# Kernel optimization log

Measured on AMD Instinct MI355X. Metric: run time of the kernel, lower is better.

Reference implementation:

```python
"""Hybrid bidirectional encoder trunk (2 layers) with parallel head groups, applied to two request groups with shared weights.

Each layer: adaLN-modulated RMSNorm -> one combined input projection whose columns are split among
  A) multi-scale centred pooling mixer (4 channel groups, windows 2/4/8/16),
  B) LongNet-style dilated sliding-window attention (8 heads, patterns (128,1),(512,4),(2048,16), partial rotary),
  C) chunked gMLP spatial gating (4 head groups, 128x128 position-mixing matrices),
-> concatenation -> one output projection -> gated residual; then adaLN-modulated RMSNorm -> squared-ReLU MLP -> gated residual.
Final RMSNorm.

Inputs:  x_prompt (BATCH, SEQ, D_MODEL), x_sample (DEC_BATCH, DEC_SEQ, D_MODEL),
         c_prompt (BATCH, D_MODEL), c_sample (DEC_BATCH, D_MODEL), weights stacked over DEPTH.
Outputs: (y_prompt (BATCH, SEQ, D_MODEL), y_sample (DEC_BATCH, DEC_SEQ, D_MODEL)).
"""
import jax, jax.numpy as jnp
from jax import lax

D_MODEL = 1024
BATCH = 2
SEQ = 16384
DEPTH = 2
DEC_BATCH = 8
DEC_SEQ = 8192

HEAD_DIM = 64
POOL_WINDOWS = (2, 4, 8, 16)
POOL_GROUPS = len(POOL_WINDOWS)
POOL_WIDTH = D_MODEL // 4
POOL_GROUP_DIM = POOL_WIDTH // POOL_GROUPS
ATTN_WIDTH = D_MODEL // 2
ATTN_HEADS = ATTN_WIDTH // HEAD_DIM
DILATED_PATTERNS = ((128, 1), (512, 4), (2048, 16))
ROT_DIM = HEAD_DIM // 4
ROPE_THETA = 500000.0
SGU_WIDTH = D_MODEL // 4
SGU_GROUPS = 4
SGU_GROUP_DIM = SGU_WIDTH // SGU_GROUPS
SGU_CHUNK = 128
MIX_WIDTH = POOL_WIDTH + ATTN_WIDTH + SGU_WIDTH
PROJ_WIDTH = POOL_WIDTH + 3 * ATTN_WIDTH + 2 * SGU_WIDTH
D_FF = 4 * D_MODEL
N_MOD = 6
EPS = 1e-6
MASK_VALUE = -1e30


def rms_norm(x, g):
    xf = x.astype(jnp.float32)
    y = xf * lax.rsqrt(jnp.mean(xf * xf, axis=-1, keepdims=True) + EPS)
    return (y * g.astype(jnp.float32)).astype(x.dtype)


def pool_mixer(h, pool_w, pool_scale):
    """h (B,S,POOL_WIDTH): centred window mean minus token, per-group linear map, per-channel scale."""
    B, S, _ = h.shape
    hf = h.astype(jnp.float32).reshape(B, S, POOL_GROUPS, POOL_GROUP_DIM)
    cs = jnp.concatenate([jnp.zeros((B, 1, POOL_GROUPS, POOL_GROUP_DIM), jnp.float32),
                          jnp.cumsum(hf, axis=1)], axis=1)
    pos = jnp.arange(S)
    outs = []
    for g, win in enumerate(POOL_WINDOWS):
        lo = jnp.clip(pos - win // 2, 0, S)
        hi = jnp.clip(pos + win // 2, 0, S)
        win_sum = cs[:, hi, g] - cs[:, lo, g]
        cnt = (hi - lo).astype(jnp.float32)[None, :, None]
        outs.append(win_sum / cnt - hf[:, :, g])
    p = jnp.stack(outs, axis=2).astype(h.dtype)
    y = jnp.einsum('bsgc,gcd->bsgd', p, pool_w).reshape(B, S, POOL_WIDTH)
    return y * pool_scale


def partial_rotary(x, pos):
    """x (B,S,H,dh); rotate the first ROT_DIM dims of each head."""
    inv_freq = ROPE_THETA ** (-jnp.arange(0, ROT_DIM, 2, dtype=jnp.float32) / ROT_DIM)
    ang = pos.astype(jnp.float32)[:, None] * inv_freq[None, :]
    cos = jnp.cos(ang)[None, :, None, :]
    sin = jnp.sin(ang)[None, :, None, :]
    xf = x.astype(jnp.float32)
    x1 = xf[..., :ROT_DIM // 2]
    x2 = xf[..., ROT_DIM // 2:ROT_DIM]
    out = jnp.concatenate([x1 * cos - x2 * sin, x2 * cos + x1 * sin, xf[..., ROT_DIM:]], axis=-1)
    return out.astype(x.dtype)


def band_attention(q, k, v, half):
    """Banded attention |i-j| <= half over (N,L,H,dh) using query blocks of size `half`
    and keys from the previous, current and next block. Returns normalised output,
    row max and softmax denominator (all float32)."""
    N, L, H, dh = q.shape
    blk = half
    nb = -(-L // blk)
    Lp = nb * blk
    qb = jnp.pad(q, ((0, 0), (0, Lp - L), (0, 0), (0, 0))).reshape(N, nb, blk, H, dh)

    def neighbourhood(t):
        tb = jnp.pad(t, ((0, 0), (blk, Lp - L + blk), (0, 0), (0, 0))).reshape(N, nb + 2, blk, H, dh)
        return jnp.concatenate([tb[:, :-2], tb[:, 1:-1], tb[:, 2:]], axis=2)

    kb = neighbourhood(k)
    vb = neighbourhood(v)
    qpos = jnp.arange(Lp).reshape(nb, blk)
    kpos = jnp.arange(nb)[:, None] * blk - blk + jnp.arange(3 * blk)[None, :]
    valid = ((jnp.abs(qpos[:, :, None] - kpos[:, None, :]) <= half)
             & (kpos[:, None, :] >= 0) & (kpos[:, None, :] < L))
    s = jnp.einsum('nbqhd,nbkhd->nbhqk', qb, kb).astype(jnp.float32) * (dh ** -0.5)
    s = jnp.where(valid[None, :, None], s, MASK_VALUE)
    m = jnp.max(s, axis=-1)
    p = jnp.exp(s - m[..., None])
    l = jnp.sum(p, axis=-1)
    o = jnp.einsum('nbhqk,nbkhd->nbqhd', p, vb.astype(jnp.float32))
    o = o / jnp.transpose(l, (0, 1, 3, 2))[..., None]
    o = o.reshape(N, Lp, H, dh)[:, :L]
    m = jnp.transpose(m, (0, 1, 3, 2)).reshape(N, Lp, H)[:, :L]
    l = jnp.transpose(l, (0, 1, 3, 2)).reshape(N, Lp, H)[:, :L]
    return o, m, l


def dilated_attention(q, k, v):
    """LongNet mixture of dilations, bidirectional: for each (window, d) each query attends to
    offsets k*d, |k*d| <= window/2 (itself included); keys gathered by stride via residue folding.
    Pattern outputs combined weighted by their softmax denominators. q,k,v (B,S,H,dh)."""
    B, S, H, dh = q.shape
    outs, ms, ls = [], [], []
    for win, d in DILATED_PATTERNS:
        half = win // (2 * d)
        Ld = S // d

        def fold(t):
            return t.reshape(B, Ld, d, H, dh).transpose(0, 2, 1, 3, 4).reshape(B * d, Ld, H, dh)

        o, m, l = band_attention(fold(q), fold(k), fold(v), half)
        outs.append(o.reshape(B, d, Ld, H, dh).transpose(0, 2, 1, 3, 4).reshape(B, S, H, dh))
        ms.append(m.reshape(B, d, Ld, H).transpose(0, 2, 1, 3).reshape(B, S, H))
        ls.append(l.reshape(B, d, Ld, H).transpose(0, 2, 1, 3).reshape(B, S, H))
    m_all = jnp.stack(ms)
    wts = jnp.stack(ls) * jnp.exp(m_all - jnp.max(m_all, axis=0, keepdims=True))
    o = jnp.sum(wts[..., None] * jnp.stack(outs), axis=0) / jnp.sum(wts, axis=0)[..., None]
    return o


def spatial_gating(z, sgu_w, sgu_b):
    """z (B,S,2*SGU_WIDTH): u * (W_s norm(v) + b) within chunks of SGU_CHUNK positions, per head group."""
    B, S, _ = z.shape
    u, v = z[..., :SGU_WIDTH], z[..., SGU_WIDTH:]
    vf = v.astype(jnp.float32).reshape(B, S // SGU_CHUNK, SGU_CHUNK, SGU_GROUPS, SGU_GROUP_DIM)
    mu = jnp.mean(vf, axis=-1, keepdims=True)
    var = jnp.mean(jnp.square(vf - mu), axis=-1, keepdims=True)
    vn = ((vf - mu) * lax.rsqrt(var + EPS)).astype(z.dtype)
    vm = jnp.einsum('gpq,bnqgc->bnpgc', sgu_w, vn) + jnp.transpose(sgu_b)[None, None, :, :, None]
    return u * vm.reshape(B, S, SGU_WIDTH)


def mixer(h, w_in, pool_w, pool_scale, sgu_w, sgu_b, w_out):
    B, S, _ = h.shape
    z = h @ w_in
    o1 = POOL_WIDTH
    o2 = o1 + ATTN_WIDTH
    o3 = o2 + ATTN_WIDTH
    o4 = o3 + ATTN_WIDTH
    za, zq, zk, zv, zc = z[..., :o1], z[..., o1:o2], z[..., o2:o3], z[..., o3:o4], z[..., o4:]
    ya = pool_mixer(za, pool_w, pool_scale)
    pos = jnp.arange(S)
    q = partial_rotary(zq.reshape(B, S, ATTN_HEADS, HEAD_DIM), pos)
    k = partial_rotary(zk.reshape(B, S, ATTN_HEADS, HEAD_DIM), pos)
    v = zv.reshape(B, S, ATTN_HEADS, HEAD_DIM)
    yb = dilated_attention(q, k, v).astype(h.dtype).reshape(B, S, ATTN_WIDTH)
    yc = spatial_gating(jax.nn.gelu(zc), sgu_w, sgu_b)
    return jnp.concatenate([ya, yb, yc], axis=-1) @ w_out


def trunk(x, c, w_ada, b_ada, g_mix, g_mlp, w_in, pool_w, pool_scale, sgu_w, sgu_b,
          w_out, w_up, w_down, g_final):
    c_act = jax.nn.silu(c)
    for l in range(DEPTH):
        mod = (c_act @ w_ada[l] + b_ada[l])[:, None, :]
        sh1, sc1, gt1, sh2, sc2, gt2 = jnp.split(mod, N_MOD, axis=-1)
        h = rms_norm(x, g_mix[l]) * (1 + sc1) + sh1
        x = x + gt1 * mixer(h, w_in[l], pool_w[l], pool_scale[l], sgu_w[l], sgu_b[l], w_out[l])
        h = rms_norm(x, g_mlp[l]) * (1 + sc2) + sh2
        x = x + gt2 * (jnp.square(jax.nn.relu(h @ w_up[l])) @ w_down[l])
    return rms_norm(x, g_final)


def setup_inputs(seed: int = 0) -> dict:
    key = jax.random.key(seed)
    ks = jax.random.split(key, 20)
    f32 = jnp.float32
    nrm = lambda k, shape, s: jax.random.normal(k, shape, f32) * s
    return {
        "x_prompt": nrm(ks[0], (BATCH, SEQ, D_MODEL), 1.0),
        "x_sample": nrm(ks[1], (DEC_BATCH, DEC_SEQ, D_MODEL), 1.0),
        "c_prompt": nrm(ks[2], (BATCH, D_MODEL), 1.0),
        "c_sample": nrm(ks[3], (DEC_BATCH, D_MODEL), 1.0),
        "w_ada": nrm(ks[4], (DEPTH, D_MODEL, N_MOD * D_MODEL), 0.5 * D_MODEL ** -0.5),
        "b_ada": nrm(ks[5], (DEPTH, N_MOD * D_MODEL), 0.02),
        "g_mix": 1.0 + nrm(ks[6], (DEPTH, D_MODEL), 0.02),
        "g_mlp": 1.0 + nrm(ks[7], (DEPTH, D_MODEL), 0.02),
        "w_in": nrm(ks[8], (DEPTH, D_MODEL, PROJ_WIDTH), D_MODEL ** -0.5),
        "pool_w": nrm(ks[9], (DEPTH, POOL_GROUPS, POOL_GROUP_DIM, POOL_GROUP_DIM), POOL_GROUP_DIM ** -0.5),
        "pool_scale": 1.0 + nrm(ks[10], (DEPTH, POOL_WIDTH), 0.02),
        "sgu_w": nrm(ks[11], (DEPTH, SGU_GROUPS, SGU_CHUNK, SGU_CHUNK), SGU_CHUNK ** -0.5),
        "sgu_b": 1.0 + nrm(ks[12], (DEPTH, SGU_GROUPS, SGU_CHUNK), 0.02),
        "w_out": nrm(ks[13], (DEPTH, MIX_WIDTH, D_MODEL), MIX_WIDTH ** -0.5),
        "w_up": nrm(ks[14], (DEPTH, D_MODEL, D_FF), D_MODEL ** -0.5),
        "w_down": nrm(ks[15], (DEPTH, D_FF, D_MODEL), D_FF ** -0.5),
        "g_final": 1.0 + nrm(ks[16], (D_MODEL,), 0.02),
    }


def reference(x_prompt, x_sample, c_prompt, c_sample, w_ada, b_ada, g_mix, g_mlp, w_in, pool_w,
              pool_scale, sgu_w, sgu_b, w_out, w_up, w_down, g_final):
    y_prompt = trunk(x_prompt, c_prompt, w_ada, b_ada, g_mix, g_mlp, w_in, pool_w, pool_scale,
                     sgu_w, sgu_b, w_out, w_up, w_down, g_final)
    y_sample = trunk(x_sample, c_sample, w_ada, b_ada, g_mix, g_mlp, w_in, pool_w, pool_scale,
                     sgu_w, sgu_b, w_out, w_up, w_down, g_final)
    return (y_prompt, y_sample)
```

## Files before the change

kernel.hip:

```cpp
#include <hip/hip_runtime.h>
#include <hip/hip_cooperative_groups.h>
#include <cstdio>
#include <cstdint>
namespace cg = cooperative_groups;
__device__ __forceinline__ int opaque_tid() { int t = threadIdx.x; asm volatile("" : "+v"(t)); return t; }
namespace pg8 {
#define PG8_LAS __attribute__((address_space(3)))
typedef unsigned short bf16_t;
typedef short bf16x8 __attribute__((ext_vector_type(8)));
typedef float f32x4 __attribute__((ext_vector_type(4)));
typedef unsigned u32x4 __attribute__((ext_vector_type(4)));
constexpr int BM = 256, BK = 64, HALF = 128, HTB = HALF * BK * 2  , STAGE_BYTES = 8 * HTB, NXCD = 8, WGM = 8;

__host__ __device__ __forceinline__ int lds_byte(int r, int c) { const int st = (r >> 4) * 2 + (c >> 5), rr = r & 15, cc = c & 31, ob = rr * 64 + cc * 2; return st * 1024 + (ob ^ (((ob >> 9) & 1) << 5)); }
__host__ __device__ __forceinline__ void stage_rc(int b, int& R, int& C) { const int st = b / 1024, sb = b % 1024, swz = sb ^ (((sb >> 9) & 1) << 5); R = (st >> 1) * 16 + swz / 64; C = (st & 1) * 32 + (swz % 64) / 2; }
__host__ __device__ __forceinline__ int perm32(int rho) { const int n = rho >> 4, i = rho & 15; return 8 * (i >> 2) + 4 * n + (i & 3); }

struct Unit { int pm, pn; };
struct Gemm { const bf16_t* A; const bf16_t* Bt; int M, N, K; };

struct StaticOrder {
    int nM, nN, nwg, G, c, rev;
    __host__ __device__ void init(int M, int N, int G_, int c_, int rev_ = 0) { nM = M / BM; nN = N / BM; nwg = nM * nN; G = G_; c = c_; rev = rev_; }
    __host__ __device__ bool next(int i, Unit& u) const {
// ... 454 lines not shown
    const int per = (TT + NGW - 1) / NGW;
    const int r0 = gw * per, r1 = (r0 + per < TT) ? r0 + per : TT;
    for (int row = r0; row < r1; ++row) {
        float* xr = X + (size_t)row * DM; const bf16_t* hr = H + (size_t)row * DM;
        const float r = 1.0f / sqrtf(rowsq[row] * (1.0f / DM) + EPS);
#pragma unroll
        for (int j = 0; j < 2; ++j) { const u32x4 hv = *(const u32x4*)(hr + 8 * lane + 512 * j);
            *(f32x4*)(xr + 8 * lane + 512 * j) = (f32x4){bf_lo(hv.x), bf_hi(hv.x), bf_lo(hv.y), bf_hi(hv.y)} * r;
            *(f32x4*)(xr + 8 * lane + 512 * j + 4) = (f32x4){bf_lo(hv.z), bf_hi(hv.z), bf_lo(hv.w), bf_hi(hv.w)} * r; }
    }
}

constexpr int KSTR = 144, VSTR = 160, ATT_V_OFF = 256 * KSTR;
struct AttnCur { int qtok, f0, Ld; };
__device__ __forceinline__ void attn_load(const bf16_t* Z, int au, int d, int tid, u32x4 (&kr)[4], u32x4 (&vr)[4], bf16x8 (&qf)[2], AttnCur& c, int& hh) {
    const int lane = tid & 63, w = tid >> 6, fr = lane & 15, fq = lane >> 4;
    const int h = au & 7, blk = au >> 3;
    int b, rb, S; row_info(blk * 128, b, rb, S);
    const int lb = (blk * 128 - rb) >> 7, nfb = S / (128 * d);
    const int rho = lb / nfb, f0 = (lb % nfb) * 128, Ld = S / d;
#pragma unroll
    for (int it = 0; it < 4; ++it) {
        const int idx = tid + NTHR * it, row = idx >> 3, ch = idx & 7, fk = f0 - 64 + row;
        const bool ok = (fk >= 0) && (fk < Ld); const int fkc = ok ? fk : ((fk < 0) ? 0 : Ld - 1);
        const bf16_t* zr = Z + (size_t)(rb + fkc * d + rho) * PROJ + h * 64 + ch * 8;
        u32x4 kv = *(const u32x4*)(zr + 768), vv = *(const u32x4*)(zr + 1280);
        if (!ok) { kv = (u32x4){0u, 0u, 0u, 0u}; vv = (u32x4){0u, 0u, 0u, 0u}; }
        kr[it] = kv; vr[it] = vv;
    }
    c.qtok = rb + (f0 + 16 * w + fr) * d + rho; c.f0 = f0; c.Ld = Ld; hh = h;
#pragma unroll
    for (int kk = 0; kk < 2; ++kk) qf[kk] = *(const bf16x8*)(Z + (size_t)c.qtok * PROJ + 256 + h * 64 + 8 * fq + 32 * kk);
}
template <bool FINAL>
__device__ __forceinline__ void attn_phase1(LAS unsigned char* lds, const bf16_t* Z, int d, bf16_t* OP, f32x2* ML, const bf16_t* OP2, const bf16_t* OP3, const f32x2* ML2, const f32x2* ML3, bf16_t* Y) {
    const int tid = opaque_tid(), lane = tid & 63, w = tid >> 6, fr = lane & 15, fq = lane >> 4, G = gridDim.x;
    constexpr int NU = 6144;
    u32x4 kr[4], vr[4]; bf16x8 qn[2]; AttnCur cn; int hn;
    int au = blockIdx.x;
    if (au >= NU) return;
    attn_load(Z, au, d, tid, kr, vr, qn, cn, hn);
#define ATTN1_USE() asm volatile("" : "+v"(kr[0]), "+v"(kr[1]), "+v"(kr[2]), "+v"(kr[3]), "+v"(vr[0]), "+v"(vr[1]), "+v"(vr[2]), "+v"(vr[3]), "+v"(qn[0]), "+v"(qn[1]))
    ATTN1_USE();
    for (; au < NU; au += G) {
#pragma unroll
        for (int it = 0; it < 4; ++it) { const int idx = tid + NTHR * it, row = idx >> 3, ch = idx & 7;
            *(LAS u32x4*)(lds + row * KSTR + ch * 16) = kr[it]; *(LAS u32x4*)(lds + ATT_V_OFF + row * VSTR + ch * 16) = vr[it]; }
        const AttnCur c = cn; const int h = hn; bf16x8 qf[2] = {qn[0], qn[1]};
        __syncthreads();
        u32x2 o2[4], o3[4]; f32x2 a2, a3;
        if (FINAL) {
            a2 = ML2[(size_t)c.qtok * 8 + h]; a3 = ML3[(size_t)c.qtok * 8 + h];
            const bf16_t* p2 = OP2 + (size_t)c.qtok * 512 + h * 64 + 4 * fq; const bf16_t* p3 = OP3 + (size_t)c.qtok * 512 + h * 64 + 4 * fq;
#pragma unroll
            for (int dd = 0; dd < 4; ++dd) { o2[dd] = *(const u32x2*)(p2 + 16 * dd); o3[dd] = *(const u32x2*)(p3 + 16 * dd); }
        }
        { const int an = (au + G < NU) ? au + G : au; attn_load(Z, an, d, tid, kr, vr, qn, cn, hn); }
        f32x4 st[9];
        {
            bf16x8 kf[18];
#pragma unroll
            for (int t = 0; t < 9; ++t)
#pragma unroll
                for (int kk = 0; kk < 2; ++kk) kf[2 * t + kk] = *(const LAS bf16x8*)(lds + (16 * w + 16 * t + fr) * KSTR + (8 * fq + 32 * kk) * 2);
            asm volatile("s_waitcnt lgkmcnt(0)" ::: "memory");
            __builtin_amdgcn_sched_barrier(0);
// ... 64 lines not shown
            u32x2 pw; pw.x = pk_bf16(st[8][0], st[8][1]); pw.y = pk_bf16(st[8][2], st[8][3]);
            const bf16x4 pf = __builtin_bit_cast(bf16x4, pw);
#pragma unroll
            for (int dd = 0; dd < 4; ++dd) ot[dd] = mfma16(vl8[dd], pf, ot[dd]);
        }
        if (!FINAL) {
            const float inv = 1.0f / lsum;
            bf16_t* op = OP + (size_t)c.qtok * 512 + h * 64 + 4 * fq;
#pragma unroll
            for (int dd = 0; dd < 4; ++dd) { u32x2 o; o.x = pk_bf16(ot[dd][0] * inv, ot[dd][1] * inv); o.y = pk_bf16(ot[dd][2] * inv, ot[dd][3] * inv); *(u32x2*)(op + 16 * dd) = o; }
            if (fq == 0) ML[(size_t)c.qtok * 8 + h] = (f32x2){mx, lsum};
        } else {
            const float M = fmaxf(mx, fmaxf(a2.x, a3.x));
            const float w1 = __builtin_amdgcn_exp2f(mx - M), w2 = a2.y * __builtin_amdgcn_exp2f(a2.x - M), w3 = a3.y * __builtin_amdgcn_exp2f(a3.x - M);
            const float inv = 1.0f / (lsum * w1 + w2 + w3);
            const float c1 = w1 * inv, c2 = w2 * inv, c3 = w3 * inv;
            bf16_t* yp = Y + (size_t)c.qtok * DM + 256 + h * 64 + 4 * fq;
#pragma unroll
            for (int dd = 0; dd < 4; ++dd) {
                const float y0 = ot[dd][0] * c1 + bf_lo(o2[dd].x) * c2 + bf_lo(o3[dd].x) * c3, y1 = ot[dd][1] * c1 + bf_hi(o2[dd].x) * c2 + bf_hi(o3[dd].x) * c3;
                const float y2 = ot[dd][2] * c1 + bf_lo(o2[dd].y) * c2 + bf_lo(o3[dd].y) * c3, y3 = ot[dd][3] * c1 + bf_hi(o2[dd].y) * c2 + bf_hi(o3[dd].y) * c3;
                u32x2 o; o.x = pk_bf16(y0, y1); o.y = pk_bf16(y2, y3); *(u32x2*)(yp + 16 * dd) = o; }
        }
        ATTN1_USE();
        __syncthreads();
    }
#undef ATTN1_USE
}

template <bool FINAL>
__device__ __forceinline__ void attn_step(LAS unsigned char* lds, const bf16_t* Z, int d, bf16_t* OP, f32x2* ML, const bf16_t* OP2, const bf16_t* OP3, const f32x2* ML2, const f32x2* ML3, bf16_t* Y,
                                          int au, int G, int tid, u32x4 (&kr)[4], u32x4 (&vr)[4], bf16x8 (&qn)[2], AttnCur& cn, int& hn) {
    const int lane = tid & 63, w = tid >> 6, fr = lane & 15, fq = lane >> 4;
    constexpr int NU = 6144;
#pragma unroll
    for (int it = 0; it < 4; ++it) { const int idx = tid + NTHR * it, row = idx >> 3, ch = idx & 7;
        *(LAS u32x4*)(lds + row * KSTR + ch * 16) = kr[it]; *(LAS u32x4*)(lds + ATT_V_OFF + row * VSTR + ch * 16) = vr[it]; }
    const AttnCur c = cn; const int h = hn; bf16x8 qf[2] = {qn[0], qn[1]};
    __syncthreads();
    u32x2 o2[4], o3[4]; f32x2 a2, a3;
    if (FINAL) {
        const bf16_t* p2 = OP2 + (size_t)c.qtok * 512 + h * 64 + 4 * fq; const bf16_t* p3 = OP3 + (size_t)c.qtok * 512 + h * 64 + 4 * fq;
#pragma unroll
        for (int dd = 0; dd < 4; ++dd) { o2[dd] = *(const u32x2*)(p2 + 16 * dd); o3[dd] = *(const u32x2*)(p3 + 16 * dd); }
    }
    attn_load(Z, (au + 2 * G < NU) ? au + 2 * G : au, d, tid, kr, vr, qn, cn, hn);
    f32x4 st[9];
    {
        bf16x8 kf[9];
#pragma unroll
// ... 102 lines not shown
            const float y2 = ot[dd][2] * c1 + bf_lo(o2[dd].y) * c2 + bf_lo(o3[dd].y) * c3, y3 = ot[dd][3] * c1 + bf_hi(o2[dd].y) * c2 + bf_hi(o3[dd].y) * c3;
            u32x2 o; o.x = pk_bf16(y0, y1); o.y = pk_bf16(y2, y3); *(u32x2*)(yp + 16 * dd) = o; }
    }
    __syncthreads();
}
template <bool FINAL>
__device__ __forceinline__ void attn_phase(LAS unsigned char* lds, const bf16_t* Z, int d, bf16_t* OP, f32x2* ML, const bf16_t* OP2, const bf16_t* OP3, const f32x2* ML2, const f32x2* ML3, bf16_t* Y) {
    const int tid = opaque_tid(), G = gridDim.x;
    constexpr int NU = 6144;
    int au = blockIdx.x;
    if (au >= NU) return;
    u32x4 krA[4], vrA[4], krB[4], vrB[4]; bf16x8 qA[2], qB[2]; AttnCur cA, cB; int hA, hB;
    attn_load(Z, au, d, tid, krA, vrA, qA, cA, hA);
    attn_load(Z, (au + G < NU) ? au + G : au, d, tid, krB, vrB, qB, cB, hB);
    for (;;) {
        attn_step<FINAL>(lds, Z, d, OP, ML, OP2, OP3, ML2, ML3, Y, au, G, tid, krA, vrA, qA, cA, hA);
        au += G; if (au >= NU) break;
        attn_step<FINAL>(lds, Z, d, OP, ML, OP2, OP3, ML2, ML3, Y, au, G, tid, krB, vrB, qB, cB, hB);
        au += G; if (au >= NU) break;
    }
}
constexpr int A2_ROWS = 384, A2_V_OFF = A2_ROWS * KSTR;
struct Attn2Cur { int qtok0, f0, Ld, dstep, p16; };
__device__ __forceinline__ void attn2_load(const bf16_t* Z, int au, int d, int tid, u32x4 (&kr)[6], u32x4 (&vr)[6], Attn2Cur& c, int& hh) {
    const int lane = tid & 63, w = tid >> 6, fr = lane & 15, fq = lane >> 4;
    const int h = au & 7, v = au >> 3, reg = v >> 5, r = v & 31;
    int b, rb, S; row_info(reg * 4096, b, rb, S);
    const int rpos = reg * 4096 - rb;
    const int ld = (r < 16) ? 4 : 2; d = 1 << ld;
    const int rho = (r < 16) ? r : ((r - 16) >> 2);
    const int f0 = (rpos >> ld) + ((r < 16) ? 0 : ((r - 16) & 3) * 256), Ld = S >> ld;
#pragma unroll
    for (int it = 0; it < 6; ++it) {
        const int idx = tid + NTHR * it, row = idx >> 3, ch = idx & 7, fk = f0 - 64 + row;
        const bool ok = (fk >= 0) && (fk < Ld); const int fkc = ok ? fk : ((fk < 0) ? 0 : Ld - 1);
        const bf16_t* zr = Z + (size_t)(rb + fkc * d + rho) * PROJ + h * 64 + ch * 8;
        u32x4 kv = *(const u32x4*)(zr + 768), vv = *(const u32x4*)(zr + 1280);
        if (!ok) { kv = (u32x4){0u, 0u, 0u, 0u}; vv = (u32x4){0u, 0u, 0u, 0u}; }
        kr[it] = kv; vr[it] = vv;
    }
    c.qtok0 = rb + (f0 + 32 * w + fr) * d + rho; c.dstep = 16 * d; c.f0 = f0; c.Ld = Ld; c.p16 = (r < 16) ? 1 : 0; hh = h;
}
__device__ __forceinline__ void attn2_loadq(const bf16_t* Z, const Attn2Cur& c, int h, int fq, bf16x8 (&qf)[2][2]) {
#pragma unroll
    for (int qi = 0; qi < 2; ++qi)
#pragma unroll
        for (int kk = 0; kk < 2; ++kk) qf[qi][kk] = *(const bf16x8*)(Z + (size_t)(c.qtok0 + qi * c.dstep) * PROJ + 256 + h * 64 + 8 * fq + 32 * kk);
}
__device__ __forceinline__ void attn2_phase(LAS unsigned char* lds, const bf16_t* Z, bf16_t* OP16, f32x2* ML16, bf16_t* OP4, f32x2* ML4) {
    const int d = 0;
    const int tid = opaque_tid(), lane = tid & 63, w = tid >> 6, fr = lane & 15, fq = lane >> 4, G = gridDim.x;
    constexpr int NU = 24 * 32 * 8;
    u32x4 kr[6], vr[6]; bf16x8 qf[2][2]; Attn2Cur cn; int hn;
    int au = blockIdx.x;
    if (au >= NU) return;
    attn2_load(Z, au, d, tid, kr, vr, cn, hn);
    attn2_loadq(Z, cn, hn, fq, qf);
    for (; au < NU; au += G) {
#pragma unroll
        for (int it = 0; it < 6; ++it) { const int idx = tid + NTHR * it, row = idx >> 3, ch = idx & 7;
            *(LAS u32x4*)(lds + row * KSTR + ch * 16) = kr[it]; *(LAS u32x4*)(lds + A2_V_OFF + row * VSTR + ch * 16) = vr[it]; }
        const Attn2Cur c = cn; const int h = hn;
        __syncthreads();
        { const int an = (au + G < NU) ? au + G : au; attn2_load(Z, an, d, tid, kr, vr, cn, hn); }
        f32x4 st[2][9];
#pragma unroll
        for (int qi = 0; qi < 2; ++qi)
#pragma unroll
            for (int tt = 0; tt < 9; ++tt) st[qi][tt] = (f32x4){0.f, 0.f, 0.f, 0.f};
#pragma unroll
        for (int kk = 0; kk < 2; ++kk) {
#pragma unroll
            for (int kh = 0; kh < 2; ++kh) {
                bf16x8 kf[5];
#pragma unroll
                for (int i = 0; i < 5; ++i) kf[i] = *(const LAS bf16x8*)(lds + (32 * w + 16 * (5 * kh + i) + fr) * KSTR + (8 * fq + 32 * kk) * 2);
                asm volatile("s_waitcnt lgkmcnt(0)" ::: "memory");
                __builtin_amdgcn_sched_barrier(0);
#pragma unroll
                for (int i = 0; i < 5; ++i) { const int kt = 5 * kh + i;
                    if (kt < 9) st[0][kt] = mfma32(kf[i], qf[0][kk], st[0][kt]);
                    if (kt > 0) st[1][kt - 1] = mfma32(kf[i], qf[1][kk], st[1][kt - 1]);
                }
                __builtin_amdgcn_sched_barrier(0);
            }
        }
        attn2_loadq(Z, cn, hn, fq, qf);
// ... 9 lines not shown
#pragma unroll
                for (int tt = 0; tt < 9; ++tt)
#pragma unroll
                    for (int j = 0; j < 4; ++j) { const int fk = fkb + 16 * (qi + tt) + 4 * fq + j; if (fk < 0 || fk >= c.Ld) st[qi][tt][j] = -1e30f; }
            }
#pragma unroll
            for (int tt = 0; tt < 9; ++tt) m = fmaxf(m, fmaxf(fmaxf(st[qi][tt][0], st[qi][tt][1]), fmaxf(st[qi][tt][2], st[qi][tt][3])));
            m = fmaxf(m, __shfl_xor(m, 16)); m = fmaxf(m, __shfl_xor(m, 32));
            float l = 0.f;
#pragma unroll
            for (int tt = 0; tt < 9; ++tt)
#pragma unroll
                for (int j = 0; j < 4; ++j) { const float p = __builtin_amdgcn_exp2f(st[qi][tt][j] - m); st[qi][tt][j] = p; l += p; }
            l += __shfl_xor(l, 16); l += __shfl_xor(l, 32);
            mx[qi] = m; lsum[qi] = l;
            __builtin_amdgcn_sched_barrier(0);
        }
        u32x2 pp[2][9];
#pragma unroll
        for (int qi = 0; qi < 2; ++qi)
#pragma unroll
            for (int tt = 0; tt < 9; ++tt) { pp[qi][tt].x = pk_bf16(st[qi][tt][0], st[qi][tt][1]); pp[qi][tt].y = pk_bf16(st[qi][tt][2], st[qi][tt][3]); }
        __builtin_amdgcn_sched_barrier(0);
        f32x4 ot[2][4];
#pragma unroll
        for (int qi = 0; qi < 2; ++qi)
#pragma unroll
            for (int dd = 0; dd < 4; ++dd) ot[qi][dd] = (f32x4){0.f, 0.f, 0.f, 0.f};
        const int tg = lane >> 4, tq = (lane >> 2) & 3, tp = lane & 3;
        const LAS unsigned char* vb = lds + A2_V_OFF + (32 * w + 4 * tg + tq) * VSTR + tp * 8;
#pragma unroll
        for (int ks = 0; ks < 5; ++ks) {
            bf16x4 vlo[4], vhi[4];
#pragma unroll
            for (int dd = 0; dd < 4; ++dd) { vlo[dd] = tr4(vb + (32 * ks) * VSTR + dd * 32); vhi[dd] = tr4(vb + (32 * ks + 16) * VSTR + dd * 32); }
            u32x4 pw0, pw1;
            pw0.x = pp[0][2 * ks].x; pw0.y = pp[0][2 * ks].y;
            if (ks < 4) { pw0.z = pp[0][2 * ks + 1].x; pw0.w = pp[0][2 * ks + 1].y; } else { pw0.z = 0u; pw0.w = 0u; }
            if (ks > 0) { pw1.x = pp[1][2 * ks - 1].x; pw1.y = pp[1][2 * ks - 1].y; } else { pw1.x = 0u; pw1.y = 0u; }
            pw1.z = pp[1][2 * ks].x; pw1.w = pp[1][2 * ks].y;
            const bf16x8 pf0 = __builtin_bit_cast(bf16x8, pw0), pf1 = __builtin_bit_cast(bf16x8, pw1);
            asm volatile("s_waitcnt lgkmcnt(0)" ::: "memory");
            __builtin_amdgcn_sched_barrier(0);
#pragma unroll
            for (int dd = 0; dd < 4; ++dd) { const bf16x4 lo = vlo[dd], hi = vhi[dd];
                const bf16x8 vf = {lo[0], lo[1], lo[2], lo[3], hi[0], hi[1], hi[2], hi[3]};
                ot[0][dd] = mfma32(vf, pf0, ot[0][dd]); ot[1][dd] = mfma32(vf, pf1, ot[1][dd]); }
            __builtin_amdgcn_sched_barrier(0);
        }
#pragma unroll
        for (int qi = 0; qi < 2; ++qi) {
            const int qtok = c.qtok0 + qi * c.dstep;
            const float inv = 1.0f / lsum[qi];
            bf16_t* op = (c.p16 ? OP16 : OP4) + (size_t)qtok * 512 + h * 64 + 4 * fq;
#pragma unroll
            for (int dd = 0; dd < 4; ++dd) { u32x2 o; o.x = pk_bf16(ot[qi][dd][0] * inv, ot[qi][dd][1] * inv); o.y = pk_bf16(ot[qi][dd][2] * inv, ot[qi][dd][3] * inv); *(u32x2*)(op + 16 * dd) = o; }
            if (fq == 0) (c.p16 ? ML16 : ML4)[(size_t)qtok * 8 + h] = (f32x2){mx[qi], lsum[qi]};
        }
        __syncthreads();
    }
}

constexpr int PSTR = 528;
__device__ __forceinline__ void pool_load(const bf16_t* Z, int tile, int tid, u32x4 (&pr)[9]) {
    int b, rb, S; row_info(tile * 128, b, rb, S);
    const int p0 = tile * 128 - rb - 8;
#pragma unroll
    for (int it = 0; it < 9; ++it) { const int idx = tid + NTHR * it, row = idx >> 5, ch = idx & 31, j = p0 + row;
        const bool ok = (j >= 0) && (j < S); const int jc = ok ? j : ((j < 0) ? 0 : S - 1);
        u32x4 v = *(const u32x4*)(Z + (size_t)(rb + jc) * PROJ + ch * 8);
        if (!ok) v = (u32x4){0u, 0u, 0u, 0u};
        pr[it] = v; }
}
template <int G_>
__device__ __forceinline__ void pool_tiles(LAS unsigned char* lds, bf16_t* Y, const bf16x8 (&wf)[2][4], const f32x4 (&sc)[4], int S, int rb, int tile, int half, int fr, int fq) {
    constexpr int HW = 1 << G_;
#pragma unroll 1
    for (int mt = 0; mt < 4; ++mt) {
        const int tl = half * 64 + mt * 16 + fr, token = tile * 128 + tl, pos = token - rb;
        const int lo = (pos - HW > 0) ? pos - HW : 0, hi = (pos + HW < S) ? pos + HW : S;
        const float inv = 1.0f / (float)(hi - lo);
        f32x4 acc[4];
#pragma unroll
        for (int dd = 0; dd < 4; ++dd) acc[dd] = (f32x4){0.f, 0.f, 0.f, 0.f};
#pragma unroll
        for (int kk = 0; kk < 2; ++kk) {
            const LAS unsigned char* base = lds + (tl + 8 - HW) * PSTR + (G_ * 64 + 32 * kk + 8 * fq) * 2;
            float s[8];
#pragma unroll
            for (int i = 0; i < 8; ++i) s[i] = 0.f;
#pragma unroll
            for (int jj = 0; jj < 2 * HW; ++jj) {
                const u32x4 v = *(const LAS u32x4*)(base + jj * PSTR);
                s[0] += bf_lo(v.x); s[1] += bf_hi(v.x); s[2] += bf_lo(v.y); s[3] += bf_hi(v.y);
// ... 20 lines not shown
    u32x4 pr[9];
    pool_load(Z, tile, tid, pr);
    const int g = w & 3, half = w >> 2;
    bf16x8 wf[2][4]; f32x4 sc[4];
#pragma unroll
    for (int kk = 0; kk < 2; ++kk)
#pragma unroll
        for (int dd = 0; dd < 4; ++dd) wf[kk][dd] = *(const bf16x8*)(pwt + (size_t)(g * 64 + 16 * dd + fr) * 64 + 32 * kk + 8 * fq);
#pragma unroll
    for (int dd = 0; dd < 4; ++dd) sc[dd] = *(const f32x4*)(pscale + g * 64 + 16 * dd + 4 * fq);
    for (; tile < NU; tile += G) {
#pragma unroll
        for (int it = 0; it < 9; ++it) { const int idx = tid + NTHR * it, row = idx >> 5, ch = idx & 31; *(LAS u32x4*)(lds + row * PSTR + ch * 16) = pr[it]; }
        __syncthreads();
        { const int tn = (tile + G < NU) ? tile + G : tile; pool_load(Z, tn, tid, pr); }
        int b, rb, S; row_info(tile * 128, b, rb, S);
        if (g == 0) pool_tiles<0>(lds, Y, wf, sc, S, rb, tile, half, fr, fq);
        else if (g == 1) pool_tiles<1>(lds, Y, wf, sc, S, rb, tile, half, fr, fq);
        else if (g == 2) pool_tiles<2>(lds, Y, wf, sc, S, rb, tile, half, fr, fq);
        else pool_tiles<3>(lds, Y, wf, sc, S, rb, tile, half, fr, fq);
        __syncthreads();
    }
}
__device__ __forceinline__ void sgu_load(const bf16_t* Z, int tile, int g, int tid, u32x4 (&vr)[2], u32x2 (&uv)[4]) {
    const int lane = tid & 63, w = tid >> 6, fr = lane & 15, fq = lane >> 4;
#pragma unroll
    for (int it = 0; it < 2; ++it) { const int idx = tid + NTHR * it, row = idx >> 3, ch = idx & 7; vr[it] = *(const u32x4*)(Z + (size_t)(tile * 128 + row) * PROJ + 2048 + g * 64 + ch * 8); }
#pragma unroll
    for (int cc = 0; cc < 4; ++cc) uv[cc] = *(const u32x2*)(Z + (size_t)(tile * 128 + 16 * w + fr) * PROJ + 1792 + g * 64 + 16 * cc + 4 * fq);
}
__device__ __forceinline__ void sgu_phase(LAS unsigned char* lds, const bf16_t* Z, bf16_t* Y, const bf16_t* sw, const float* sb) {
    const int tid = opaque_tid(), lane = tid & 63, w = tid >> 6, fr = lane & 15, fq = lane >> 4;
    const int G4 = gridDim.x >> 2;
    constexpr int NT = 768;
    const int g = blockIdx.x & 3;
    int tile = blockIdx.x >> 2;
    if ((int)blockIdx.x >= 4 * G4 || tile >= NT) return;
    u32x4 vr[2]; u32x2 un_uv[4];
    sgu_load(Z, tile, g, tid, vr, un_uv);
    u32x2 wlo[4], whi[4];
    { const bf16_t* wrow = sw + (size_t)(g * 128 + 16 * w + fr) * 128 + 4 * fq;
#pragma unroll
      for (int ks = 0; ks < 4; ++ks) { wlo[ks] = *(const u32x2*)(wrow + 32 * ks); whi[ks] = *(const u32x2*)(wrow + 32 * ks + 16); } }
    float bias = sb[g * 128 + 16 * w + fr];
    asm volatile("" : "+v"(vr[0]), "+v"(vr[1]), "+v"(un_uv[0]), "+v"(un_uv[1]), "+v"(un_uv[2]), "+v"(un_uv[3]));
    asm volatile("" : "+v"(wlo[0]), "+v"(wlo[1]), "+v"(wlo[2]), "+v"(wlo[3]), "+v"(whi[0]), "+v"(whi[1]), "+v"(whi[2]), "+v"(whi[3]), "+v"(bias));
    for (; tile < NT; tile += G4) {
        const int t0 = tile * 128;
#pragma unroll
        for (int it = 0; it < 2; ++it) {
            const int idx = tid + NTHR * it, row = idx >> 3, ch = idx & 7;
            const u32x4 v = vr[it];
            float x[8] = {bf_lo(v.x), bf_hi(v.x), bf_lo(v.y), bf_hi(v.y), bf_lo(v.z), bf_hi(v.z), bf_lo(v.w), bf_hi(v.w)};
            float s = ((x[0] + x[1]) + (x[2] + x[3])) + ((x[4] + x[5]) + (x[6] + x[7]));
            s += __shfl_xor(s, 1); s += __shfl_xor(s, 2); s += __shfl_xor(s, 4);
            const float mu = s * (1.0f / 64.0f);
            float q = 0.f;
#pragma unroll
            for (int i = 0; i < 8; ++i) { x[i] -= mu; q += x[i] * x[i]; }
            q += __shfl_xor(q, 1); q += __shfl_xor(q, 2); q += __shfl_xor(q, 4);
            const float rstd = 1.0f / sqrtf(q * (1.0f / 64.0f) + EPS);
            u32x4 o; o.x = pk_bf16(x[0] * rstd, x[1] * rstd); o.y = pk_bf16(x[2] * rstd, x[3] * rstd); o.z = pk_bf16(x[4] * rstd, x[5] * rstd); o.w = pk_bf16(x[6] * rstd, x[7] * rstd);
            *(LAS u32x4*)(lds + row * VSTR + ch * 16) = o;
        }
        __syncthreads();
        const int token = t0 + 16 * w + fr;
        u32x2 uv[4];
#pragma unroll
        for (int cc = 0; cc < 4; ++cc) uv[cc] = un_uv[cc];
        sgu_load(Z, (tile + G4 < NT) ? tile + G4 : tile, g, tid, vr, un_uv);
        f32x4 acc[4];
#pragma unroll
        for (int cc = 0; cc < 4; ++cc) acc[cc] = (f32x4){0.f, 0.f, 0.f, 0.f};
        const int tg = lane >> 4, tq = (lane >> 2) & 3, tp = lane & 3;
        const LAS unsigned char* vb = lds + (4 * tg + tq) * VSTR + tp * 8;
#pragma unroll
        for (int ks = 0; ks < 4; ++ks) {
            const u32x4 ww = {wlo[ks].x, wlo[ks].y, whi[ks].x, whi[ks].y};
            const bf16x8 wf = __builtin_bit_cast(bf16x8, ww);
#pragma unroll
            for (int cc = 0; cc < 4; ++cc) { const bf16x4 lo = tr4(vb + (32 * ks) * VSTR + cc * 32), hi = tr4(vb + (32 * ks + 16) * VSTR + cc * 32);
                const bf16x8 vf = {lo[0], lo[1], lo[2], lo[3], hi[0], hi[1], hi[2], hi[3]}; acc[cc] = mfma32(vf, wf, acc[cc]); }
        }
#pragma unroll
        for (int cc = 0; cc < 4; ++cc) {
            u32x2 o; o.x = pk_bf16((acc[cc][0] + bias) * bf_lo(uv[cc].x), (acc[cc][1] + bias) * bf_hi(uv[cc].x)); o.y = pk_bf16((acc[cc][2] + bias) * bf_lo(uv[cc].y), (acc[cc][3] + bias) * bf_hi(uv[cc].y));
            *(u32x2*)(Y + (size_t)token * DM + 768 + g * 64 + 16 * cc + 4 * fq) = o; }
        asm volatile("" : "+v"(vr[0]), "+v"(vr[1]), "+v"(un_uv[0]), "+v"(un_uv[1]), "+v"(un_uv[2]), "+v"(un_uv[3]));
        __syncthreads();
    }
}

constexpr int N_PHASES = 15;
__global__ void __launch_bounds__(NTHR, 2) fwd_kernel(Args A) {
    extern __shared__ __attribute__((aligned(16))) unsigned char lds_raw[];
    LAS unsigned char* lds = (LAS unsigned char*)lds_raw;
    cg::grid_group grid = cg::this_grid();
    unsigned char* ws = A.ws;
    const int G = gridDim.x;
    bf16_t* H = (bf16_t*)(ws + WS_H); bf16_t* Zb = (bf16_t*)(ws + WS_Z); bf16_t* Yb = (bf16_t*)(ws + WS_Y); bf16_t* Ub = (bf16_t*)(ws + WS_U);
    bf16_t* OP2 = (bf16_t*)A.out; bf16_t* OP3 = (bf16_t*)A.out + (size_t)TT * 512;
    f32x2* ML2 = (f32x2*)(ws + WS_ML2); f32x2* ML3 = (f32x2*)(ws + WS_ML3);
    const float* mod = (const float*)(ws + WS_MOD);
    const int lo = A.ph_lo, hi = A.ph_hi;
#ifndef PHMASK
#define PHMASK 0x1FF
#endif
#define PM(i) (((PHMASK) >> (i)) & 1)
#ifndef REP_N1
#define REP_N1 1
#endif
// ... 8 lines not shown
#endif
#ifndef REP_G3
#define REP_G3 1
#endif
#define IN(k) (lo <= (k) && (k) < hi)
#define SEAM(k) do { if (IN(k) && IN((k) + 1)) grid.sync(); } while (0)
    if (PM(0) && IN(0)) { p0_prologue(A, lds); }
    SEAM(0);
    float* rowsq = (float*)(ws + WS_ROWSQ); float* shw = (float*)(ws + WS_SHW);
    if (PM(1) && IN(1)) prep_phase(A.x_p, A.x_s, A.g_mix, mod, H, rowsq, mod, (const bf16_t*)(ws + WS_WIN), (const bf16_t*)(ws + WS_WUP), shw);
    SEAM(1);
    for (int l = 0; l < 2; ++l) {
        const int pb = 2 + 6 * l;
        const float* modl = mod + (size_t)l * NB * 6144;
        const float* shwl = shw + (size_t)l * (NB * 6400);
        if (PM(2) && IN(pb + 0)) for (int rep = 0; rep < REP_G1; ++rep) {
            pg8::Gemm g{H, (const bf16_t*)(ws + WS_WIN) + (size_t)l * PROJ * DM, TT, PROJ, DM}; pg8::StaticOrder S; S.init(TT, PROJ, G, (int)blockIdx.x);
            pg8::EpiZ E{Zb, (const float*)(ws + WS_ROPE), rowsq + (size_t)(2 * l) * TT, shwl};
            pg8::gemm_phase<pg8::EpiZ, pg8::StaticOrder, true, true>(lds, g, S, E);
        }
        SEAM(pb + 0);
        if (PM(3) && IN(pb + 1)) for (int rep = 0; rep < REP_MA; ++rep) {
            const bf16_t* pwt = (const bf16_t*)(ws + WS_PWT) + (size_t)l * 4 * 4096; const bf16_t* sw = (const bf16_t*)(ws + WS_SGUW) + (size_t)l * 4 * 16384;
            attn2_phase(lds, Zb, OP3, ML3, OP2, ML2);
            sgu_phase(lds, Zb, Yb, sw, A.sgu_b + l * 512);
            pool_phase(lds, Zb, Yb, pwt, A.pool_scale + l * 256);
        }
        SEAM(pb + 1);
        if (PM(4) && IN(pb + 2)) for (int rep = 0; rep < REP_MB; ++rep) {
            attn_phase1<true>(lds, Zb, 1, nullptr, nullptr, OP2, OP3, ML2, ML3, Yb);
        }
        SEAM(pb + 2);
        if (PM(5) && IN(pb + 3)) {
            pg8::Gemm g{Yb, (const bf16_t*)(ws + WS_WOUT) + (size_t)l * DM * DM, TT, DM, DM}; pg8::StaticOrder S; S.init(TT, DM, G, (int)blockIdx.x);
            pg8::EpiRes E{A.x_p, A.x_s, H, A.g_mix + l * DM, modl + 1024, modl + 2048, H, A.g_mlp + l * DM, modl + 4096, rowsq + (size_t)(2 * l + 1) * TT};
            pg8::gemm_phase<pg8::EpiRes, pg8::StaticOrder, true, true>(lds, g, S, E);
        }
        SEAM(pb + 3);
        if (PM(6) && IN(pb + 4)) for (int rep = 0; rep < REP_G3; ++rep) {
            pg8::Gemm g{H, (const bf16_t*)(ws + WS_WUP) + (size_t)l * DFF * DM, TT, DFF, DM}; pg8::StaticOrder S; S.init(TT, DFF, G, (int)blockIdx.x);
            pg8::EpiRelu2 E{Ub, DFF, rowsq + (size_t)(2 * l + 1) * TT, shwl + NB * 2304};
            pg8::gemm_phase<pg8::EpiRelu2, pg8::StaticOrder, true, true>(lds, g, S, E);
        }
        SEAM(pb + 4);
        if (PM(7) && IN(pb + 5)) {
            pg8::Gemm g{Ub, (const bf16_t*)(ws + WS_WDOWN) + (size_t)l * DM * DFF, TT, DM, DFF}; pg8::StaticOrder S; S.init(TT, DM, G, (int)blockIdx.x, 1);
            pg8::EpiRes E{A.x_p, A.x_s, H, A.g_mlp + l * DM, modl + 4096, modl + 5120, H, (l == 0) ? A.g_mix + DM : A.g_final, (l == 0) ? mod + (size_t)NB * 6144 + 1024 : (const float*)nullptr, rowsq + (size_t)(2 * l + 2) * TT};
            pg8::gemm_phase<pg8::EpiRes, pg8::StaticOrder, true, true>(lds, g, S, E);
        }
        SEAM(pb + 5);
    }
    if (PM(8) && IN(14)) final_norm_phase(A.out, H, rowsq + (size_t)4 * TT);
#undef IN
// ... 33 lines not shown
```

Before: 5.947 ms.

## Run final dense attention pattern through two-query-tile attn2 kernel and rebalance SGU work

The dense window-128 pattern with its merge of the dilated partials now runs through the attn2 path, where each workgroup handles two 128-query tiles over a shared 384-row K/V window, replacing the one-tile attn_phase1. This loads fewer K/V rows per query and halves the unit count. SGU work is now spread over all workgroups as (tile, group) units, reloading the weight fragments only when the group changes. Out-of-range K/V loads become predicated instead of clamped-then-zeroed, and some asm register pins are removed, which may change register allocation.

New measurement: 5.881 ms. About the same (-1.1%).

```diff
diff --git a/kernel.hip b/kernel.hip
--- a/kernel.hip
+++ b/kernel.hip
@@ -500,10 +500,8 @@
 #pragma unroll
     for (int it = 0; it < 4; ++it) {
         const int idx = tid + NTHR * it, row = idx >> 3, ch = idx & 7, fk = f0 - 64 + row;
-        const bool ok = (fk >= 0) && (fk < Ld); const int fkc = ok ? fk : ((fk < 0) ? 0 : Ld - 1);
-        const bf16_t* zr = Z + (size_t)(rb + fkc * d + rho) * PROJ + h * 64 + ch * 8;
-        u32x4 kv = *(const u32x4*)(zr + 768), vv = *(const u32x4*)(zr + 1280);
-        if (!ok) { kv = (u32x4){0u, 0u, 0u, 0u}; vv = (u32x4){0u, 0u, 0u, 0u}; }
+        u32x4 kv = {0u, 0u, 0u, 0u}, vv = {0u, 0u, 0u, 0u};
+        if (fk >= 0 && fk < Ld) { const bf16_t* zr = Z + (size_t)(rb + fk * d + rho) * PROJ + h * 64 + ch * 8; kv = *(const u32x4*)(zr + 768); vv = *(const u32x4*)(zr + 1280); }
         kr[it] = kv; vr[it] = vv;
     }
     c.qtok = rb + (f0 + 16 * w + fr) * d + rho; c.f0 = f0; c.Ld = Ld; hh = h;
@@ -518,8 +516,6 @@
     int au = blockIdx.x;
     if (au >= NU) return;
     attn_load(Z, au, d, tid, kr, vr, qn, cn, hn);
-#define ATTN1_USE() asm volatile("" : "+v"(kr[0]), "+v"(kr[1]), "+v"(kr[2]), "+v"(kr[3]), "+v"(vr[0]), "+v"(vr[1]), "+v"(vr[2]), "+v"(vr[3]), "+v"(qn[0]), "+v"(qn[1]))
-    ATTN1_USE();
     for (; au < NU; au += G) {
 #pragma unroll
         for (int it = 0; it < 4; ++it) { const int idx = tid + NTHR * it, row = idx >> 3, ch = idx & 7;
@@ -630,10 +626,8 @@
                 const float y2 = ot[dd][2] * c1 + bf_lo(o2[dd].y) * c2 + bf_lo(o3[dd].y) * c3, y3 = ot[dd][3] * c1 + bf_hi(o2[dd].y) * c2 + bf_hi(o3[dd].y) * c3;
                 u32x2 o; o.x = pk_bf16(y0, y1); o.y = pk_bf16(y2, y3); *(u32x2*)(yp + 16 * dd) = o; }
         }
-        ATTN1_USE();
         __syncthreads();
     }
-#undef ATTN1_USE
 }
 
 template <bool FINAL>
@@ -782,21 +776,20 @@
 }
 constexpr int A2_ROWS = 384, A2_V_OFF = A2_ROWS * KSTR;
 struct Attn2Cur { int qtok0, f0, Ld, dstep, p16; };
+template <bool FINAL>
 __device__ __forceinline__ void attn2_load(const bf16_t* Z, int au, int d, int tid, u32x4 (&kr)[6], u32x4 (&vr)[6], Attn2Cur& c, int& hh) {
     const int lane = tid & 63, w = tid >> 6, fr = lane & 15, fq = lane >> 4;
-    const int h = au & 7, v = au >> 3, reg = v >> 5, r = v & 31;
-    int b, rb, S; row_info(reg * 4096, b, rb, S);
-    const int rpos = reg * 4096 - rb;
-    const int ld = (r < 16) ? 4 : 2; d = 1 << ld;
-    const int rho = (r < 16) ? r : ((r - 16) >> 2);
-    const int f0 = (rpos >> ld) + ((r < 16) ? 0 : ((r - 16) & 3) * 256), Ld = S >> ld;
+    const int h = au & 7, v = au >> 3, reg = FINAL ? 0 : (v >> 5), r = FINAL ? 0 : (v & 31);
+    int b, rb, S; row_info(FINAL ? v * 256 : reg * 4096, b, rb, S);
+    const int rpos = (FINAL ? v * 256 : reg * 4096) - rb;
+    const int ld = FINAL ? 0 : ((r < 16) ? 4 : 2); d = 1 << ld;
+    const int rho = FINAL ? 0 : ((r < 16) ? r : ((r - 16) >> 2));
+    const int f0 = (rpos >> ld) + ((FINAL || r < 16) ? 0 : ((r - 16) & 3) * 256), Ld = S >> ld;
 #pragma unroll
     for (int it = 0; it < 6; ++it) {
         const int idx = tid + NTHR * it, row = idx >> 3, ch = idx & 7, fk = f0 - 64 + row;
-        const bool ok = (fk >= 0) && (fk < Ld); const int fkc = ok ? fk : ((fk < 0) ? 0 : Ld - 1);
-        const bf16_t* zr = Z + (size_t)(rb + fkc * d + rho) * PROJ + h * 64 + ch * 8;
-        u32x4 kv = *(const u32x4*)(zr + 768), vv = *(const u32x4*)(zr + 1280);
-        if (!ok) { kv = (u32x4){0u, 0u, 0u, 0u}; vv = (u32x4){0u, 0u, 0u, 0u}; }
+        u32x4 kv = {0u, 0u, 0u, 0u}, vv = {0u, 0u, 0u, 0u};
+        if (fk >= 0 && fk < Ld) { const bf16_t* zr = Z + (size_t)(rb + fk * d + rho) * PROJ + h * 64 + ch * 8; kv = *(const u32x4*)(zr + 768); vv = *(const u32x4*)(zr + 1280); }
         kr[it] = kv; vr[it] = vv;
     }
     c.qtok0 = rb + (f0 + 32 * w + fr) * d + rho; c.dstep = 16 * d; c.f0 = f0; c.Ld = Ld; c.p16 = (r < 16) ? 1 : 0; hh = h;
@@ -807,14 +800,15 @@
 #pragma unroll
         for (int kk = 0; kk < 2; ++kk) qf[qi][kk] = *(const bf16x8*)(Z + (size_t)(c.qtok0 + qi * c.dstep) * PROJ + 256 + h * 64 + 8 * fq + 32 * kk);
 }
-__device__ __forceinline__ void attn2_phase(LAS unsigned char* lds, const bf16_t* Z, bf16_t* OP16, f32x2* ML16, bf16_t* OP4, f32x2* ML4) {
+template <bool FINAL>
+__device__ __forceinline__ void attn2_phase(LAS unsigned char* lds, const bf16_t* Z, bf16_t* OP16, f32x2* ML16, bf16_t* OP4, f32x2* ML4, bf16_t* Y) {
     const int d = 0;
     const int tid = opaque_tid(), lane = tid & 63, w = tid >> 6, fr = lane & 15, fq = lane >> 4, G = gridDim.x;
-    constexpr int NU = 24 * 32 * 8;
+    constexpr int NU = FINAL ? 3072 : 24 * 32 * 8;
     u32x4 kr[6], vr[6]; bf16x8 qf[2][2]; Attn2Cur cn; int hn;
     int au = blockIdx.x;
     if (au >= NU) return;
-    attn2_load(Z, au, d, tid, kr, vr, cn, hn);
+    attn2_load<FINAL>(Z, au, d, tid, kr, vr, cn, hn);
     attn2_loadq(Z, cn, hn, fq, qf);
     for (; au < NU; au += G) {
 #pragma unroll
@@ -822,7 +816,7 @@
             *(LAS u32x4*)(lds + row * KSTR + ch * 16) = kr[it]; *(LAS u32x4*)(lds + A2_V_OFF + row * VSTR + ch * 16) = vr[it]; }
         const Attn2Cur c = cn; const int h = hn;
         __syncthreads();
-        { const int an = (au + G < NU) ? au + G : au; attn2_load(Z, an, d, tid, kr, vr, cn, hn); }
+        { const int an = (au + G < NU) ? au + G : au; attn2_load<FINAL>(Z, an, d, tid, kr, vr, cn, hn); }
         f32x4 st[2][9];
 #pragma unroll
         for (int qi = 0; qi < 2; ++qi)
@@ -878,6 +872,16 @@
 #pragma unroll
             for (int tt = 0; tt < 9; ++tt) { pp[qi][tt].x = pk_bf16(st[qi][tt][0], st[qi][tt][1]); pp[qi][tt].y = pk_bf16(st[qi][tt][2], st[qi][tt][3]); }
         __builtin_amdgcn_sched_barrier(0);
+        u32x2 o16[2][4], o4[2][4]; f32x2 a16[2], a4[2];
+        if (FINAL) {
+#pragma unroll
+            for (int qi = 0; qi < 2; ++qi) { const int qtok = c.qtok0 + qi * c.dstep;
+                a16[qi] = ML16[(size_t)qtok * 8 + h]; a4[qi] = ML4[(size_t)qtok * 8 + h];
+                const bf16_t* p16 = OP16 + (size_t)qtok * 512 + h * 64 + 4 * fq; const bf16_t* p4 = OP4 + (size_t)qtok * 512 + h * 64 + 4 * fq;
+#pragma unroll
+                for (int dd = 0; dd < 4; ++dd) { o16[qi][dd] = *(const u32x2*)(p16 + 16 * dd); o4[qi][dd] = *(const u32x2*)(p4 + 16 * dd); } }
+            __builtin_amdgcn_sched_barrier(0);
+        }
         f32x4 ot[2][4];
 #pragma unroll
         for (int qi = 0; qi < 2; ++qi)
@@ -907,11 +911,25 @@
 #pragma unroll
         for (int qi = 0; qi < 2; ++qi) {
             const int qtok = c.qtok0 + qi * c.dstep;
-            const float inv = 1.0f / lsum[qi];
-            bf16_t* op = (c.p16 ? OP16 : OP4) + (size_t)qtok * 512 + h * 64 + 4 * fq;
-#pragma unroll
-            for (int dd = 0; dd < 4; ++dd) { u32x2 o; o.x = pk_bf16(ot[qi][dd][0] * inv, ot[qi][dd][1] * inv); o.y = pk_bf16(ot[qi][dd][2] * inv, ot[qi][dd][3] * inv); *(u32x2*)(op + 16 * dd) = o; }
-            if (fq == 0) (c.p16 ? ML16 : ML4)[(size_t)qtok * 8 + h] = (f32x2){mx[qi], lsum[qi]};
+            if (!FINAL) {
+                const float inv = 1.0f / lsum[qi];
+                bf16_t* op = (c.p16 ? OP16 : OP4) + (size_t)qtok * 512 + h * 64 + 4 * fq;
+#pragma unroll
+                for (int dd = 0; dd < 4; ++dd) { u32x2 o; o.x = pk_bf16(ot[qi][dd][0] * inv, ot[qi][dd][1] * inv); o.y = pk_bf16(ot[qi][dd][2] * inv, ot[qi][dd][3] * inv); *(u32x2*)(op + 16 * dd) = o; }
+                if (fq == 0) (c.p16 ? ML16 : ML4)[(size_t)qtok * 8 + h] = (f32x2){mx[qi], lsum[qi]};
+            } else {
+                const f32x2 a2 = a4[qi], a3 = a16[qi];
+                const float M = fmaxf(mx[qi], fmaxf(a2.x, a3.x));
+                const float w1 = __builtin_amdgcn_exp2f(mx[qi] - M), w2 = a2.y * __builtin_amdgcn_exp2f(a2.x - M), w3 = a3.y * __builtin_amdgcn_exp2f(a3.x - M);
+                const float inv = 1.0f / (lsum[qi] * w1 + w2 + w3);
+                const float c1 = w1 * inv, c2 = w2 * inv, c3 = w3 * inv;
+                bf16_t* yp = Y + (size_t)qtok * DM + 256 + h * 64 + 4 * fq;
+#pragma unroll
+                for (int dd = 0; dd < 4; ++dd) { const u32x2 p2 = o4[qi][dd], p3 = o16[qi][dd];
+                    const float y0 = ot[qi][dd][0] * c1 + bf_lo(p2.x) * c2 + bf_lo(p3.x) * c3, y1 = ot[qi][dd][1] * c1 + bf_hi(p2.x) * c2 + bf_hi(p3.x) * c3;
+                    const float y2 = ot[qi][dd][2] * c1 + bf_lo(p2.y) * c2 + bf_lo(p3.y) * c3, y3 = ot[qi][dd][3] * c1 + bf_hi(p2.y) * c2 + bf_hi(p3.y) * c3;
+                    u32x2 o; o.x = pk_bf16(y0, y1); o.y = pk_bf16(y2, y3); *(u32x2*)(yp + 16 * dd) = o; }
+            }
         }
         __syncthreads();
     }
@@ -923,9 +941,8 @@
     const int p0 = tile * 128 - rb - 8;
 #pragma unroll
     for (int it = 0; it < 9; ++it) { const int idx = tid + NTHR * it, row = idx >> 5, ch = idx & 31, j = p0 + row;
-        const bool ok = (j >= 0) && (j < S); const int jc = ok ? j : ((j < 0) ? 0 : S - 1);
-        u32x4 v = *(const u32x4*)(Z + (size_t)(rb + jc) * PROJ + ch * 8);
-        if (!ok) v = (u32x4){0u, 0u, 0u, 0u};
+        u32x4 v = {0u, 0u, 0u, 0u};
+        if (j >= 0 && j < S) v = *(const u32x4*)(Z + (size_t)(rb + j) * PROJ + ch * 8);
         pr[it] = v; }
 }
 template <int G_>
@@ -992,31 +1009,28 @@
         __syncthreads();
     }
 }
-__device__ __forceinline__ void sgu_load(const bf16_t* Z, int tile, int g, int tid, u32x4 (&vr)[2], u32x2 (&uv)[4]) {
-    const int lane = tid & 63, w = tid >> 6, fr = lane & 15, fq = lane >> 4;
+__device__ __forceinline__ void sgu_load(const bf16_t* Z, int un, int tid, u32x4 (&vr)[2], u32x2 (&uv)[4]) {
+    const int tile = un >> 2, g = un & 3, lane = tid & 63, w = tid >> 6, fr = lane & 15, fq = lane >> 4;
 #pragma unroll
     for (int it = 0; it < 2; ++it) { const int idx = tid + NTHR * it, row = idx >> 3, ch = idx & 7; vr[it] = *(const u32x4*)(Z + (size_t)(tile * 128 + row) * PROJ + 2048 + g * 64 + ch * 8); }
 #pragma unroll
     for (int cc = 0; cc < 4; ++cc) uv[cc] = *(const u32x2*)(Z + (size_t)(tile * 128 + 16 * w + fr) * PROJ + 1792 + g * 64 + 16 * cc + 4 * fq);
 }
 __device__ __forceinline__ void sgu_phase(LAS unsigned char* lds, const bf16_t* Z, bf16_t* Y, const bf16_t* sw, const float* sb) {
-    const int tid = opaque_tid(), lane = tid & 63, w = tid >> 6, fr = lane & 15, fq = lane >> 4;
-    const int G4 = gridDim.x >> 2;
-    constexpr int NT = 768;
-    const int g = blockIdx.x & 3;
-    int tile = blockIdx.x >> 2;
-    if ((int)blockIdx.x >= 4 * G4 || tile >= NT) return;
+    const int tid = opaque_tid(), lane = tid & 63, w = tid >> 6, fr = lane & 15, fq = lane >> 4, G = gridDim.x;
+    constexpr int NU = 3072;
+    int un = blockIdx.x;
+    if (un >= NU) return;
     u32x4 vr[2]; u32x2 un_uv[4];
-    sgu_load(Z, tile, g, tid, vr, un_uv);
-    u32x2 wlo[4], whi[4];
-    { const bf16_t* wrow = sw + (size_t)(g * 128 + 16 * w + fr) * 128 + 4 * fq;
-#pragma unroll
-      for (int ks = 0; ks < 4; ++ks) { wlo[ks] = *(const u32x2*)(wrow + 32 * ks); whi[ks] = *(const u32x2*)(wrow + 32 * ks + 16); } }
-    float bias = sb[g * 128 + 16 * w + fr];
-    asm volatile("" : "+v"(vr[0]), "+v"(vr[1]), "+v"(un_uv[0]), "+v"(un_uv[1]), "+v"(un_uv[2]), "+v"(un_uv[3]));
-    asm volatile("" : "+v"(wlo[0]), "+v"(wlo[1]), "+v"(wlo[2]), "+v"(wlo[3]), "+v"(whi[0]), "+v"(whi[1]), "+v"(whi[2]), "+v"(whi[3]), "+v"(bias));
-    for (; tile < NT; tile += G4) {
-        const int t0 = tile * 128;
+    sgu_load(Z, un, tid, vr, un_uv);
+    int gcur = -1; u32x2 wlo[4], whi[4]; float bias = 0.f;
+    for (; un < NU; un += G) {
+        const int tile = un >> 2, g = un & 3, t0 = tile * 128;
+        if (g != gcur) { gcur = g;
+            const bf16_t* wrow = sw + (size_t)(g * 128 + 16 * w + fr) * 128 + 4 * fq;
+#pragma unroll
+            for (int ks = 0; ks < 4; ++ks) { wlo[ks] = *(const u32x2*)(wrow + 32 * ks); whi[ks] = *(const u32x2*)(wrow + 32 * ks + 16); }
+            bias = sb[g * 128 + 16 * w + fr]; }
 #pragma unroll
         for (int it = 0; it < 2; ++it) {
             const int idx = tid + NTHR * it, row = idx >> 3, ch = idx & 7;
@@ -1038,7 +1052,7 @@
         u32x2 uv[4];
 #pragma unroll
         for (int cc = 0; cc < 4; ++cc) uv[cc] = un_uv[cc];
-        sgu_load(Z, (tile + G4 < NT) ? tile + G4 : tile, g, tid, vr, un_uv);
+        { const int nn = (un + G < NU) ? un + G : un; sgu_load(Z, nn, tid, vr, un_uv); }
         f32x4 acc[4];
 #pragma unroll
         for (int cc = 0; cc < 4; ++cc) acc[cc] = (f32x4){0.f, 0.f, 0.f, 0.f};
@@ -1056,7 +1070,6 @@
         for (int cc = 0; cc < 4; ++cc) {
             u32x2 o; o.x = pk_bf16((acc[cc][0] + bias) * bf_lo(uv[cc].x), (acc[cc][1] + bias) * bf_hi(uv[cc].x)); o.y = pk_bf16((acc[cc][2] + bias) * bf_lo(uv[cc].y), (acc[cc][3] + bias) * bf_hi(uv[cc].y));
             *(u32x2*)(Y + (size_t)token * DM + 768 + g * 64 + 16 * cc + 4 * fq) = o; }
-        asm volatile("" : "+v"(vr[0]), "+v"(vr[1]), "+v"(un_uv[0]), "+v"(un_uv[1]), "+v"(un_uv[2]), "+v"(un_uv[3]));
         __syncthreads();
     }
 }
@@ -1111,13 +1124,13 @@
         SEAM(pb + 0);
         if (PM(3) && IN(pb + 1)) for (int rep = 0; rep < REP_MA; ++rep) {
             const bf16_t* pwt = (const bf16_t*)(ws + WS_PWT) + (size_t)l * 4 * 4096; const bf16_t* sw = (const bf16_t*)(ws + WS_SGUW) + (size_t)l * 4 * 16384;
-            attn2_phase(lds, Zb, OP3, ML3, OP2, ML2);
+            attn2_phase<false>(lds, Zb, OP3, ML3, OP2, ML2, nullptr);
             sgu_phase(lds, Zb, Yb, sw, A.sgu_b + l * 512);
             pool_phase(lds, Zb, Yb, pwt, A.pool_scale + l * 256);
         }
         SEAM(pb + 1);
         if (PM(4) && IN(pb + 2)) for (int rep = 0; rep < REP_MB; ++rep) {
-            attn_phase1<true>(lds, Zb, 1, nullptr, nullptr, OP2, OP3, ML2, ML3, Yb);
+            attn2_phase<true>(lds, Zb, OP3, ML3, OP2, ML2, Yb);
         }
         SEAM(pb + 2);
         if (PM(5) && IN(pb + 3)) {
```
